# Kernel optimization log

Hardware: AMD Instinct MI355X
Metric: run time of the kernel (lower is better)

Reference implementation:

```python
import jax
import jax.numpy as jnp
from jax import lax

D_MODEL = 2048
BATCH = 1
SEQ = 8192
DEPTH = 2

MEM_LEN = 256
HEAD_DIM = 128
N_MIX_HEADS = D_MODEL // HEAD_DIM
MEM_HEADS = 4
MEM_W = MEM_HEADS * HEAD_DIM
ATTN_GROUPS = ((128, 1), (512, 4), (2048, 16))
ATTN_HEADS = N_MIX_HEADS - MEM_HEADS
HEADS_PER_GROUP = ATTN_HEADS // len(ATTN_GROUPS)
ATTN_W = ATTN_HEADS * HEAD_DIM
ATTN_OUT_W = HEADS_PER_GROUP * HEAD_DIM
BLK = 128
SGU_GROUPS = ATTN_HEADS
SGU_GROUP_DIM = HEAD_DIM
SGU_W = SGU_GROUPS * SGU_GROUP_DIM
SGU_CHUNK = 128
ROT_DIM = HEAD_DIM // 4
ROPE_THETA = 500000.0
FFN_HIDDEN = ((8 * D_MODEL // 3 + 255) // 256) * 256
NORM_EPS = 1e-6
LN_EPS = 1e-5
NEG_INF = -1e30


def _rms_norm(x, g):
    xf = x.astype(jnp.float32)
    y = xf * lax.rsqrt(jnp.mean(xf * xf, axis=-1, keepdims=True) + NORM_EPS)
    return (y * g.astype(jnp.float32)).astype(x.dtype)


def _layer_norm(x, g, b):
    xf = x.astype(jnp.float32)
    mu = jnp.mean(xf, axis=-1, keepdims=True)
    var = jnp.mean(jnp.square(xf - mu), axis=-1, keepdims=True)
    y = (xf - mu) * lax.rsqrt(var + LN_EPS)
    return (y * g.astype(jnp.float32) + b.astype(jnp.float32)).astype(x.dtype)


def _partial_rotary(t, positions):
    half = ROT_DIM // 2
    inv_freq = ROPE_THETA ** (-jnp.arange(half, dtype=jnp.float32) / half)
    ang = positions.astype(jnp.float32)[:, :, None] * inv_freq
    cos = jnp.cos(ang)[:, :, None, :]
    sin = jnp.sin(ang)[:, :, None, :]
    tf = t.astype(jnp.float32)
    x1 = tf[..., :half]
    x2 = tf[..., half:ROT_DIM]
    rot = jnp.concatenate([x1 * cos - x2 * sin, x2 * cos + x1 * sin, tf[..., ROT_DIM:]], axis=-1)
    return rot.astype(t.dtype)


def _dilated_group(q, k, v, window, dilation):
    b, s, h, dh = q.shape
    n_back = window // dilation
    span = dilation * BLK
    sp = -(-s // span) * span
    length = sp // dilation
    nb = length // BLK

    def to_blocks(t):
        t = jnp.pad(t, ((0, 0), (0, sp - s), (0, 0), (0, 0)))
        t = t.reshape(b, length, dilation, h, dh).transpose(0, 2, 3, 1, 4)
        return t.reshape(b, dilation, h, nb, BLK, dh)

    def with_prev(t):
        prev = jnp.pad(t[:, :, :, :-1], ((0, 0), (0, 0), (0, 0), (1, 0), (0, 0), (0, 0)))
        return jnp.concatenate([prev, t], axis=4)

    qb = to_blocks(q)
    kb = with_prev(to_blocks(k))
    vb = with_prev(to_blocks(v))
    logits = jnp.einsum('brhnqd,brhnkd->brhnqk', qb, kb,
                        preferred_element_type=jnp.float32) * (dh ** -0.5)
    qi = jnp.arange(BLK)[:, None]
    ki = jnp.arange(2 * BLK)[None, :]
    dist = BLK + qi - ki
    band = (dist >= 0) & (dist <= n_back)
    first = (jnp.arange(nb) == 0)[:, None, None]
    mask = band[None] & (jnp.logical_not(first) | (ki >= BLK)[None])
    logits = jnp.where(mask, logits, NEG_INF)
    lse = jax.nn.logsumexp(logits, axis=-1)
    p = jnp.exp(logits - lse[..., None])
    out = jnp.einsum('brhnqk,brhnkd->brhnqd', p.astype(v.dtype), vb)
    out = out.reshape(b, dilation, h, length, dh).transpose(0, 3, 1, 2, 4).reshape(b, sp, h, dh)[:, :s]
    lse = lse.reshape(b, dilation, h, length).transpose(0, 3, 1, 2).reshape(b, sp, h)[:, :s]
    return out, lse


def _dilated_attention_mixer(h, positions, w_in):
    b, s, _ = h.shape
    proj = h @ w_in
    q, k, v, q_mem = jnp.split(proj, [ATTN_W, 2 * ATTN_W, 3 * ATTN_W], axis=-1)
    q = _partial_rotary(q.reshape(b, s, ATTN_HEADS, HEAD_DIM), positions)
    k = _partial_rotary(k.reshape(b, s, ATTN_HEADS, HEAD_DIM), positions)
    v = v.reshape(b, s, ATTN_HEADS, HEAD_DIM)
    outs, lses = [], []
    for g, (window, dilation) in enumerate(ATTN_GROUPS):
        sl = slice(g * HEADS_PER_GROUP, (g + 1) * HEADS_PER_GROUP)
        o, l = _dilated_group(q[:, :, sl], k[:, :, sl], v[:, :, sl], window, dilation)
        outs.append(o)
        lses.append(l)
    w = jax.nn.softmax(jnp.stack(lses, axis=0), axis=0)
    merged = jnp.einsum('gbsh,gbshd->bshd', w.astype(v.dtype), jnp.stack(outs, axis=0))
    return merged.reshape(b, s, ATTN_OUT_W), q_mem


def _spatial_gating_mixer(h, w_in, ln_g, ln_b, w_spatial, b_spatial):
    b, s, _ = h.shape
    proj = h @ w_in
    u, v, q_mem = jnp.split(proj, [SGU_W, 2 * SGU_W], axis=-1)
    u = jax.nn.gelu(u)
    v = _layer_norm(jax.nn.gelu(v), ln_g, ln_b)
    v = v.reshape(b, s // SGU_CHUNK, SGU_CHUNK, SGU_GROUPS, SGU_GROUP_DIM)
    causal = jnp.tril(jnp.ones((SGU_CHUNK, SGU_CHUNK), dtype=bool))
    w_s = jnp.where(causal[None], w_spatial, 0.0).astype(v.dtype)
    mixed = jnp.einsum('gts,bnsgc->bntgc', w_s, v) + b_spatial.T[None, None, :, :, None]
    return u * mixed.reshape(b, s, SGU_W), q_mem


def _memory_attention(q_mem, mem_n, w_mem_kv):
    b, s, _ = q_mem.shape
    kv = mem_n @ w_mem_kv
    k, v = jnp.split(kv, 2, axis=-1)
    q = q_mem.reshape(b, s, MEM_HEADS, HEAD_DIM)
    k = k.reshape(b, -1, MEM_HEADS, HEAD_DIM)
    v = v.reshape(b, -1, MEM_HEADS, HEAD_DIM)
    logits = jnp.einsum('bshd,bmhd->bhsm', q, k,
                        preferred_element_type=jnp.float32) * (HEAD_DIM ** -0.5)
    p = jax.nn.softmax(logits, axis=-1)
    out = jnp.einsum('bhsm,bmhd->bshd', p.astype(v.dtype), v)
    return out.reshape(b, s, MEM_W)


def _swiglu(h, w_gate, w_up, w_down):
    return (jax.nn.silu(h @ w_gate) * (h @ w_up)) @ w_down


def setup_inputs(seed: int = 0) -> dict:
    key = jax.random.key(seed)
    ks = jax.random.split(key, 24)
    n_a = (DEPTH + 1) // 2
    n_b = DEPTH // 2

    def dense(k, shape, fan_in):
        return jax.random.normal(k, shape, jnp.float32) * (fan_in ** -0.5)

    def gain(k, shape):
        return 1.0 + 0.02 * jax.random.normal(k, shape, jnp.float32)

    def small(k, shape):
        return 0.02 * jax.random.normal(k, shape, jnp.float32)

    x = jax.random.normal(ks[0], (BATCH, SEQ, D_MODEL), jnp.float32)
    mem = jax.random.normal(ks[1], (BATCH, MEM_LEN, D_MODEL), jnp.float32)
    offset = jax.random.randint(ks[2], (BATCH, 1), 0, 4096, dtype=jnp.int32)
    positions = offset + jnp.arange(SEQ, dtype=jnp.int32)[None, :]
    return {
        'x': x,
        'mem': mem,
        'positions': positions,
        'mix_norm': gain(ks[3], (DEPTH, D_MODEL)),
        'mem_norm': gain(ks[4], (DEPTH, D_MODEL)),
        'w_mem_kv': dense(ks[5], (DEPTH, D_MODEL, 2 * MEM_W), D_MODEL),
        'ffn_norm': gain(ks[6], (DEPTH, D_MODEL)),
        'w_gate': dense(ks[7], (DEPTH, D_MODEL, FFN_HIDDEN), D_MODEL),
        'w_up': dense(ks[8], (DEPTH, D_MODEL, FFN_HIDDEN), D_MODEL),
        'w_down': dense(ks[9], (DEPTH, FFN_HIDDEN, D_MODEL), FFN_HIDDEN),
        'attn_w_in': dense(ks[10], (n_a, D_MODEL, 3 * ATTN_W + MEM_W), D_MODEL),
        'attn_w_out': dense(ks[11], (n_a, ATTN_OUT_W + MEM_W, D_MODEL), ATTN_OUT_W + MEM_W),
        'sgu_w_in': dense(ks[12], (n_b, D_MODEL, 2 * SGU_W + MEM_W), D_MODEL),
        'sgu_ln_g': gain(ks[13], (n_b, SGU_W)),
        'sgu_ln_b': small(ks[14], (n_b, SGU_W)),
        'sgu_w_spatial': dense(ks[15], (n_b, SGU_GROUPS, SGU_CHUNK, SGU_CHUNK), SGU_CHUNK),
        'sgu_b_spatial': gain(ks[16], (n_b, SGU_GROUPS, SGU_CHUNK)),
        'sgu_w_out': dense(ks[17], (n_b, SGU_W + MEM_W, D_MODEL), SGU_W + MEM_W),
        'final_norm': gain(ks[18], (D_MODEL,)),
    }


def reference(x, mem, positions, mix_norm, mem_norm, w_mem_kv, ffn_norm, w_gate, w_up, w_down,
              attn_w_in, attn_w_out, sgu_w_in, sgu_ln_g, sgu_ln_b, sgu_w_spatial, sgu_b_spatial,
              sgu_w_out, final_norm):
    for i in range(DEPTH):
        j = i // 2
        h = _rms_norm(x, mix_norm[i])
        if i % 2 == 0:
            mix_out, q_mem = _dilated_attention_mixer(h, positions, attn_w_in[j])
            w_out = attn_w_out[j]
        else:
            mix_out, q_mem = _spatial_gating_mixer(h, sgu_w_in[j], sgu_ln_g[j], sgu_ln_b[j],
                                                   sgu_w_spatial[j], sgu_b_spatial[j])
            w_out = sgu_w_out[j]
        mem_out = _memory_attention(q_mem, _rms_norm(mem, mem_norm[i]), w_mem_kv[i])
        x = x + jnp.concatenate([mix_out, mem_out], axis=-1) @ w_out
        x = x + _swiglu(_rms_norm(x, ffn_norm[i]), w_gate[i], w_up[i], w_down[i])
    return _rms_norm(x, final_norm)
```

## Files before the change

kernel.hip:

```cpp
#include <hip/hip_runtime.h>
#include <hip/hip_cooperative_groups.h>
#include <cstdio>
#include <cstddef>
namespace cg = cooperative_groups;

#define LAS __attribute__((address_space(3)))
typedef unsigned short bf16_t;
typedef short bf16x8 __attribute__((ext_vector_type(8)));
typedef short bf16x4 __attribute__((ext_vector_type(4)));
typedef float f32x4 __attribute__((ext_vector_type(4)));
typedef float f32x2 __attribute__((ext_vector_type(2)));
typedef unsigned u32x4 __attribute__((ext_vector_type(4)));
typedef unsigned u32x2 __attribute__((ext_vector_type(2)));

constexpr int SEQ = 8192, DM = 2048, FF = 5632;
constexpr int NIN0 = 5120, NIN1 = 3584;
constexpr int LDS_CTL = 140288;
constexpr int LDS_BYTES = LDS_CTL + 16;

constexpr size_t O_BAR = 0;
constexpr size_t BAR_BYTES = 16384;
constexpr size_t O_WIN0 = O_BAR + BAR_BYTES;
constexpr size_t O_WOUT0 = O_WIN0 + (size_t)5120 * 2048 * 2;
constexpr size_t O_WIN1 = O_WOUT0 + (size_t)2048 * 1024 * 2;
// ... 281 lines not shown
          asm volatile("" : "+v"(fr_e), "+v"(fq_e));
          E(acc, cur, wr, wc, fr_e, fq_e); }
        if (!has_next) break;
#pragma unroll
        for (int a = 0; a < 2; ++a)
#pragma unroll
            for (int b = 0; b < 2; ++b)
#pragma unroll
                for (int m = 0; m < 4; ++m)
#pragma unroll
                    for (int n = 0; n < 2; ++n) acc[a][b][m][n] = (f32x4){0.f, 0.f, 0.f, 0.f};
        cur = nxt; cA = nA; cB = nB; ++ui;
        if constexpr (ALIGN_EPI) { if (wr == 1) PG8_BAR; }
    }
    PG8_WAIT_V(0);
    if constexpr (!ALIGN_EPI) { if (wr == 0) PG8_BAR; }
    PG8_BAR;
#undef PG8_SA
#undef PG8_SB
#undef PG8_STAGE
#undef PG8_LDA
#undef PG8_LDB
#undef PG8_MMA
#undef PG8_WAIT_V
#undef PG8_WAIT_L
#undef PG8_BAR
#undef PG8_SCHED
}
}

constexpr int CV_PREP = 11456, CV_S7 = 13696, CV_S5 = 18176, CV_S1 = 20992, CV_END = 23808;
struct TileDesc { const float* src; bf16_t* dst; const float* gk; int N, K; };
__device__ __forceinline__ TileDesc tile_make(const float* W, int K, int N, bf16_t* WT, int mode, int r, const float* gain) {
    const int nblk = N >> 6, kb = r / nblk, nb = r - kb * nblk, n0 = nb * 64, k0 = kb * 64;
    int drow0 = n0;
    if (mode) drow0 = 256 * (n0 >> 7) + (n0 & 127) + (mode == 2 ? 128 : 0);
    TileDesc d; d.src = W + (size_t)k0 * N + n0; d.dst = WT + (size_t)drow0 * K + k0; d.gk = gain ? gain + k0 : nullptr; d.N = N; d.K = K; return d;
}
__device__ __forceinline__ TileDesc tile_decode(const Params __attribute__((address_space(4)))* pp, unsigned char* ws, int it) {
    constexpr int TG = 2816;
    int r = it;
    if (r < 2560) return tile_make(pp->attn_w_in, 2048, 5120, (bf16_t*)(ws + O_WIN0), 0, r, nullptr); r -= 2560;
    if (r < 512) return tile_make(pp->attn_w_out, 1024, 2048, (bf16_t*)(ws + O_WOUT0), 0, r, nullptr); r -= 512;
    if (r < 1024) { const int l = r >> 9; return tile_make(pp->w_mem_kv + (size_t)l * 2048 * 1024, 2048, 1024, (bf16_t*)(ws + O_WKV) + (size_t)l * 1024 * 2048, 0, r & 511, nullptr); } r -= 1024;
    if (r < TG) return tile_make(pp->w_gate, 2048, 5632, (bf16_t*)(ws + O_WGU), 1, r, pp->ffn_norm); r -= TG;
    if (r < TG) return tile_make(pp->w_up, 2048, 5632, (bf16_t*)(ws + O_WGU), 2, r, pp->ffn_norm); r -= TG;
    if (r < TG) return tile_make(pp->w_up + (size_t)2048 * 5632, 2048, 5632, (bf16_t*)(ws + O_WGU) + (size_t)11264 * 2048, 2, r, pp->ffn_norm + DM); r -= TG;
    if (r < TG) return tile_make(pp->w_gate + (size_t)2048 * 5632, 2048, 5632, (bf16_t*)(ws + O_WGU) + (size_t)11264 * 2048, 1, r, pp->ffn_norm + DM); r -= TG;
    if (r < 1792) return tile_make(pp->sgu_w_in, 2048, 3584, (bf16_t*)(ws + O_WIN1), 0, r, pp->mix_norm + DM); r -= 1792;
    if (r < 1024) return tile_make(pp->sgu_w_out, 2048, 2048, (bf16_t*)(ws + O_WOUT1), 0, r, nullptr); r -= 1024;
    if (r < TG) return tile_make(pp->w_down, 5632, 2048, (bf16_t*)(ws + O_WDN), 0, r, nullptr); r -= TG;
    return tile_make(pp->w_down + (size_t)5632 * 2048, 5632, 2048, (bf16_t*)(ws + O_WDN) + (size_t)2048 * 5632, 0, r, nullptr);
}
__device__ __forceinline__ void tile_load(const TileDesc& d, f32x4 (&v)[16], int lane) {
    const float* p = d.src + (size_t)(lane >> 4) * d.N + 4 * (lane & 15);
#pragma unroll
    for (int i = 0; i < 16; ++i) v[i] = *(const f32x4*)(p + (size_t)(4 * i) * d.N);
}
__device__ __forceinline__ void tile_store(const TileDesc& d, const f32x4 (&v)[16], LAS float* scr, int lane) {
    const int r4 = lane >> 4, c4 = lane & 15;
#pragma unroll
    for (int i = 0; i < 16; ++i) {
        const float gg = d.gk ? d.gk[4 * i + r4] : 1.0f;
        LAS float* q = scr + (4 * i + r4) * 65 + 4 * c4;
        q[0] = v[i].x * gg; q[1] = v[i].y * gg; q[2] = v[i].z * gg; q[3] = v[i].w * gg;
    }
    LDS_WAIT();
    const int c = lane & 7;
#pragma unroll
    for (int j = 0; j < 8; ++j) {
        const int n = (lane >> 3) + 8 * j; const LAS float* s = scr + (8 * c) * 65 + n;
        u32x4 o; o.x = cvt_pk_bf16(s[0 * 65], s[1 * 65]); o.y = cvt_pk_bf16(s[2 * 65], s[3 * 65]); o.z = cvt_pk_bf16(s[4 * 65], s[5 * 65]); o.w = cvt_pk_bf16(s[6 * 65], s[7 * 65]);
        *(u32x4*)(d.dst + (size_t)n * d.K + 8 * c) = o;
    }
    LDS_WAIT();
}
__device__ __forceinline__ void convert_tiles(const Params __attribute__((address_space(4)))* pp, unsigned char* ws, int lo, int hi, int w0, int nw, LAS float* scr, int lane) {
    int it = lo + w0;
    if (it >= hi) return;
    TileDesc d0 = tile_decode(pp, ws, it);
    f32x4 v[16], vn[16];
    tile_load(d0, v, lane);
    for (;;) {
        const int it1 = it + nw; const bool has = it1 < hi;
        TileDesc d1 = d0;
        if (has) { d1 = tile_decode(pp, ws, it1); tile_load(d1, vn, lane); }
        tile_store(d0, v, scr, lane);
        if (!has) break;
#pragma unroll
        for (int i = 0; i < 16; ++i) v[i] = vn[i];
        d0 = d1; it = it1;
    }
}
__device__ __forceinline__ void rms_row(const float* xrow, const float* g, bf16_t* obf, float* of32, int lane) {
    const f32x4* xr = (const f32x4*)xrow + lane; const f32x4* gr = (const f32x4*)g + lane;
    f32x4 v[8]; float s = 0.f;
#pragma unroll
    for (int j = 0; j < 8; ++j) { v[j] = xr[64 * j]; s += (v[j].x * v[j].x + v[j].y * v[j].y) + (v[j].z * v[j].z + v[j].w * v[j].w); }
    const float rstd = rsqrtf(wave_sum(s) * (1.0f / 2048.0f) + 1e-6f);
    if (obf) {
        u32x2* o8 = (u32x2*)obf + lane;
#pragma unroll
        for (int j = 0; j < 8; ++j) { const f32x4 gg = gr[64 * j]; const f32x4 o = v[j] * rstd * gg; u32x2 w; w.x = cvt_pk_bf16(o.x, o.y); w.y = cvt_pk_bf16(o.z, o.w); o8[64 * j] = w; }
    } else {
        f32x4* o16 = (f32x4*)of32 + lane;
#pragma unroll
        for (int j = 0; j < 8; ++j) { const f32x4 gg = gr[64 * j]; o16[64 * j] = v[j] * rstd * gg; }
    }
}

constexpr int KS_PITCH = 272, VT_PITCH = 528, VT_OFF = 256 * KS_PITCH;
struct HalfRegs { u32x4 k[4]; u32x4 va[2], vb[2]; };
__device__ __forceinline__ void half_fetch(HalfRegs& h, const bf16_t* kp, const bf16_t* vp, unsigned kvs, int tid) {
    const int wid = tid >> 6, lane = tid & 63;
    { const int ch = tid & 15, r0 = tid >> 4;
#pragma unroll
      for (int i = 0; i < 4; ++i) h.k[i] = *(const u32x4*)(kp + (size_t)(r0 + 32 * i) * kvs + 8 * ch); }
    { const int cl = lane & 3, pair = (lane >> 2) + 16 * (wid & 3);
      const bf16_t* v0 = vp + (size_t)(2 * pair) * kvs;
#pragma unroll
      for (int i = 0; i < 2; ++i) { const int c = cl + 4 * ((wid >> 2) + 2 * i); h.va[i] = *(const u32x4*)(v0 + 8 * c); h.vb[i] = *(const u32x4*)(v0 + kvs + 8 * c); } }
}
__device__ __forceinline__ void half_commit(const HalfRegs& h, LAS unsigned char* lds, int slot, int tid) {
    const int wid = tid >> 6, lane = tid & 63;
    LAS unsigned char* Ks = lds + slot * (128 * KS_PITCH);
    LAS unsigned char* Vt = lds + VT_OFF + slot * 256;
    { const int ch = tid & 15, r0 = tid >> 4;
#pragma unroll
      for (int i = 0; i < 4; ++i) *(LAS u32x4*)(Ks + (r0 + 32 * i) * KS_PITCH + ch * 16) = h.k[i]; }
    { const int cl = lane & 3, pair = (lane >> 2) + 16 * (wid & 3);
#pragma unroll
      for (int i = 0; i < 2; ++i) { const int c = cl + 4 * ((wid >> 2) + 2 * i); const u32x4 a = h.va[i], b = h.vb[i];
          LAS unsigned char* dst = Vt + (8 * c) * VT_PITCH + 4 * pair;
          *(LAS unsigned*)(dst + 0 * VT_PITCH) = (a.x & 0xffffu) | (b.x << 16);
          *(LAS unsigned*)(dst + 1 * VT_PITCH) = (a.x >> 16) | (b.x & 0xffff0000u);
          *(LAS unsigned*)(dst + 2 * VT_PITCH) = (a.y & 0xffffu) | (b.y << 16);
          *(LAS unsigned*)(dst + 3 * VT_PITCH) = (a.y >> 16) | (b.y & 0xffff0000u);
          *(LAS unsigned*)(dst + 4 * VT_PITCH) = (a.z & 0xffffu) | (b.z << 16);
          *(LAS unsigned*)(dst + 5 * VT_PITCH) = (a.z >> 16) | (b.z & 0xffff0000u);
          *(LAS unsigned*)(dst + 6 * VT_PITCH) = (a.w & 0xffffu) | (b.w << 16);
          *(LAS unsigned*)(dst + 7 * VT_PITCH) = (a.w >> 16) | (b.w & 0xffff0000u); } }
}
__device__ __forceinline__ void q_fetch(bf16x8 (&qf)[4], const bf16_t* qp, unsigned qs, int tid) {
    const int wid = tid >> 6, lane = tid & 63, l15 = lane & 15, quad = lane >> 4;
    const bf16_t* qrow = qp + (size_t)(16 * wid + l15) * qs + 8 * quad;
#pragma unroll
    for (int ks = 0; ks < 4; ++ks) qf[ks] = *(const bf16x8*)(qrow + 32 * ks);
}
__device__ __forceinline__ void attn_compute(LAS unsigned char* lds, const bf16x8 (&qf)[4], int p, bf16_t* op, unsigned os, float* lp, unsigned ls, bool masked, bool first, int tid) {
    const int wid = __builtin_amdgcn_readfirstlane(tid >> 6), lane = tid & 63, l15 = lane & 15, quad = lane >> 4;
    LAS unsigned char* Ks = lds;
    LAS unsigned char* Vt = lds + VT_OFF;
    f32x4 s[16];
#pragma unroll
    for (int kt = 0; kt < 16; ++kt) {
        f32x4 a = (f32x4){0.f, 0.f, 0.f, 0.f};
        if (!masked || (kt >= wid && kt <= wid + 8)) {
            const int pt = (kt + 8 * p) & 15;
#pragma unroll
            for (int ks = 0; ks < 4; ++ks) { const bf16x8 kf = *(const LAS bf16x8*)(Ks + (16 * pt + l15) * KS_PITCH + ks * 64 + quad * 16);
                a = __builtin_amdgcn_mfma_f32_16x16x32_bf16(kf, qf[ks], a, 0, 0, 0); }
        }
        s[kt] = a;
    }
    constexpr float SC = 0.08838834764831845f * 1.4426950408889634f;
    const int qi = 16 * wid + l15;
    float mx = -3.0e38f;
#pragma unroll
    for (int kt = 0; kt < 16; ++kt)
#pragma unroll
        for (int j = 0; j < 4; ++j) { const int key = 16 * kt + 4 * quad + j;
            const bool ok = !masked || (key >= qi && key <= qi + 128 && (!first || key >= 128));
            const float v = ok ? s[kt][j] * SC : -1.0e30f; s[kt][j] = v; mx = fmaxf(mx, v); }
    mx = fmaxf(mx, __shfl_xor(mx, 16)); mx = fmaxf(mx, __shfl_xor(mx, 32));
    float sum = 0.f;
#pragma unroll
    for (int kt = 0; kt < 16; ++kt)
#pragma unroll
        for (int j = 0; j < 4; ++j) { const float pp_ = __builtin_amdgcn_exp2f(s[kt][j] - mx); s[kt][j] = pp_; sum += pp_; }
    sum += __shfl_xor(sum, 16); sum += __shfl_xor(sum, 32);
    bf16x8 pb[8];
#pragma unroll
    for (int t = 0; t < 8; ++t) { u32x4 w; w.x = cvt_pk_bf16(s[2 * t][0], s[2 * t][1]); w.y = cvt_pk_bf16(s[2 * t][2], s[2 * t][3]);
        w.z = cvt_pk_bf16(s[2 * t + 1][0], s[2 * t + 1][1]); w.w = cvt_pk_bf16(s[2 * t + 1][2], s[2 * t + 1][3]); pb[t] = __builtin_bit_cast(bf16x8, w); }
    const float inv = 1.0f / sum;
    bf16_t* orow = op + (size_t)qi * os + 4 * quad;
#pragma unroll
    for (int dt = 0; dt < 8; ++dt) {
        f32x4 a = (f32x4){0.f, 0.f, 0.f, 0.f};
#pragma unroll
        for (int t = 0; t < 8; ++t) {
            if (!masked || (2 * t + 1 >= wid && 2 * t <= wid + 8)) {
                const int pt = (t + 4 * p) & 7;
                const LAS unsigned char* vr = Vt + (16 * dt + l15) * VT_PITCH + (32 * pt + 4 * quad) * 2;
                const u32x2 lo = *(const LAS u32x2*)vr, hi = *(const LAS u32x2*)(vr + 32);
                u32x4 w; w.x = lo.x; w.y = lo.y; w.z = hi.x; w.w = hi.y;
                a = __builtin_amdgcn_mfma_f32_16x16x32_bf16(__builtin_bit_cast(bf16x8, w), pb[t], a, 0, 0, 0);
            }
        }
        u32x2 w; w.x = cvt_pk_bf16(a[0] * inv, a[1] * inv); w.y = cvt_pk_bf16(a[2] * inv, a[3] * inv);
        *(u32x2*)(orow + 16 * dt) = w;
    }
    if (lp && quad == 0) lp[(size_t)qi * ls] = (mx + __log2f(sum)) * 0.6931471805599453f;
}
__device__ __forceinline__ void attn_run(LAS unsigned char* lds, int n0, int nit, const bf16_t* qp, unsigned qbs, unsigned qs, const bf16_t* kp, const bf16_t* vp, unsigned kbs, unsigned kvs,
                                         bf16_t* op, unsigned obs, unsigned os, float* lp, unsigned lbs, unsigned ls, bool masked, int tid) {
    HalfRegs hr; bf16x8 qf[4];
    __syncthreads();
    {
        HalfRegs h2;
        if (kbs == 0) {
            half_fetch(hr, kp, vp, kvs, tid); half_fetch(h2, kp + (size_t)128 * kvs, vp + (size_t)128 * kvs, kvs, tid);
            q_fetch(qf, qp + (size_t)n0 * qbs, qs, tid);
            half_commit(hr, lds, 0, tid); half_commit(h2, lds, 1, tid);
        } else {
            const int mprev = n0 > 0 ? n0 - 1 : 0;
            half_fetch(hr, kp + (size_t)mprev * kbs, vp + (size_t)mprev * kbs, kvs, tid); half_fetch(h2, kp + (size_t)n0 * kbs, vp + (size_t)n0 * kbs, kvs, tid);
            q_fetch(qf, qp + (size_t)n0 * qbs, qs, tid);
            half_commit(hr, lds, (n0 - 1) & 1, tid); half_commit(h2, lds, n0 & 1, tid);
        }
    }
    __syncthreads();
#pragma unroll 1
    for (int j = 0; j < nit; ++j) {
        const int n = n0 + j; const bool more = j + 1 < nit;
        if (more && kbs != 0) half_fetch(hr, kp + (size_t)(n + 1) * kbs, vp + (size_t)(n + 1) * kbs, kvs, tid);
        attn_compute(lds, qf, kbs == 0 ? 0 : ((n - 1) & 1), op + (size_t)n * obs, os, lp ? lp + (size_t)n * lbs : nullptr, ls, masked, masked && n == 0, tid);
        if (more) {
            __syncthreads();
            q_fetch(qf, qp + (size_t)(n + 1) * qbs, qs, tid);
            if (kbs != 0) half_commit(hr, lds, (n + 1) & 1, tid);
            __syncthreads();
        }
    }
}

struct SguRegs { u32x4 a[2], b[2]; int st[4]; bf16x8 wf[4]; };
__device__ __forceinline__ void sgu_fetch(SguRegs& R, const bf16_t* proj, const u64* stats, const bf16_t* wsp, int n, int g, int tid) {
    const int wid = tid >> 6, lane = tid & 63, l15 = lane & 15, quad = lane >> 4;
    { const bf16_t* wrow = wsp + (size_t)g * 16384 + (size_t)(16 * wid + l15) * 128 + 8 * quad;
#pragma unroll
      for (int ks = 0; ks < 4; ++ks) R.wf[ks] = *(const bf16x8*)(wrow + 32 * ks); }
    const int cl = lane & 3, pair = (lane >> 2) + 16 * (wid & 3);
    const int row0 = 128 * n + 2 * pair;
#pragma unroll
    for (int k = 0; k < 4; ++k) R.st[k] = ((const int*)stats)[2 * row0 + k];
    const bf16_t* v0 = proj + (size_t)row0 * NIN1 + 1536 + 128 * g;
#pragma unroll
    for (int i = 0; i < 2; ++i) { const int c = cl + 4 * ((wid >> 2) + 2 * i); R.a[i] = *(const u32x4*)(v0 + 8 * c); R.b[i] = *(const u32x4*)(v0 + NIN1 + 8 * c); }
}
__device__ __forceinline__ void sgu_commit(const SguRegs& R, LAS unsigned char* lds, const float* lng, const float* lnb, int g, int tid) {
    const int wid = tid >> 6, lane = tid & 63;
    LAS unsigned char* Vt = lds + VT_OFF;
    const int cl = lane & 3, pair = (lane >> 2) + 16 * (wid & 3);
    const float s0 = (float)R.st[0] * (1.0f / 65536.0f), q0 = (float)R.st[1] * (1.0f / 65536.0f), s1 = (float)R.st[2] * (1.0f / 65536.0f), q1 = (float)R.st[3] * (1.0f / 65536.0f);
    const float mu0 = s0 * (1.0f / 1536.0f), mu1 = s1 * (1.0f / 1536.0f);
    const float rs0 = rsqrtf(fmaxf(q0 * (1.0f / 1536.0f) - mu0 * mu0, 0.f) + 1e-5f), rs1 = rsqrtf(fmaxf(q1 * (1.0f / 1536.0f) - mu1 * mu1, 0.f) + 1e-5f);
#pragma unroll
    for (int i = 0; i < 2; ++i) { const int c = cl + 4 * ((wid >> 2) + 2 * i);
        const u32x4 a = R.a[i], b = R.b[i];
        const f32x4 g0 = *(const f32x4*)(lng + 128 * g + 8 * c), g1 = *(const f32x4*)(lng + 128 * g + 8 * c + 4);
        const f32x4 b0 = *(const f32x4*)(lnb + 128 * g + 8 * c), b1 = *(const f32x4*)(lnb + 128 * g + 8 * c + 4);
        const unsigned aw[4] = {a.x, a.y, a.z, a.w}, bw[4] = {b.x, b.y, b.z, b.w};
        const float gg[8] = {g0.x, g0.y, g0.z, g0.w, g1.x, g1.y, g1.z, g1.w}, bb[8] = {b0.x, b0.y, b0.z, b0.w, b1.x, b1.y, b1.z, b1.w};
        LAS unsigned char* dst = Vt + (8 * c) * VT_PITCH + 4 * pair;
#pragma unroll
        for (int e = 0; e < 8; ++e) {
            const float xa = (e & 1) ? bf_hi(aw[e >> 1]) : bf_lo(aw[e >> 1]);
            const float xb = (e & 1) ? bf_hi(bw[e >> 1]) : bf_lo(bw[e >> 1]);
            const float ya = (xa - mu0) * rs0 * gg[e] + bb[e], yb = (xb - mu1) * rs1 * gg[e] + bb[e];
            *(LAS unsigned*)(dst + e * VT_PITCH) = cvt_pk_bf16(ya, yb);
        } }
}
__device__ __forceinline__ void sgu_compute(const bf16x8 (&wf)[4], LAS unsigned char* lds, const bf16_t* proj, const float* bsp, bf16_t* cat, int n, int g, int tid) {
    const int wid = __builtin_amdgcn_readfirstlane(tid >> 6), lane = tid & 63, l15 = lane & 15, quad = lane >> 4;
    LAS unsigned char* Vt = lds + VT_OFF;
    const int t = 16 * wid + l15;
    const float bias = bsp[g * 128 + t];
    const size_t grow = (size_t)(128 * n + t);
    const bf16_t* urow = proj + grow * NIN1 + 128 * g + 4 * quad;
    bf16_t* orow = cat + grow * 2048 + 128 * g + 4 * quad;
    u32x2 uu[8];
#pragma unroll
    for (int ct = 0; ct < 8; ++ct) uu[ct] = *(const u32x2*)(urow + 16 * ct);
#pragma unroll
    for (int ct = 0; ct < 8; ++ct) {
        f32x4 a = (f32x4){0.f, 0.f, 0.f, 0.f};
#pragma unroll
        for (int ks = 0; ks < 4; ++ks) {
            if (32 * ks <= 16 * wid + 15) {
                const bf16x8 vf = *(const LAS bf16x8*)(Vt + (16 * ct + l15) * VT_PITCH + ks * 64 + quad * 16);
                a = __builtin_amdgcn_mfma_f32_16x16x32_bf16(vf, wf[ks], a, 0, 0, 0);
            }
        }
        u32x2 w; w.x = cvt_pk_bf16((a[0] + bias) * bf_lo(uu[ct].x), (a[1] + bias) * bf_hi(uu[ct].x)); w.y = cvt_pk_bf16((a[2] + bias) * bf_lo(uu[ct].y), (a[3] + bias) * bf_hi(uu[ct].y));
        *(u32x2*)(orow + 16 * ct) = w;
    }
}
__device__ __forceinline__ void sgu_run(LAS unsigned char* lds, const bf16_t* proj, const u64* stats, const float* lng, const float* lnb, const bf16_t* wsp, const float* bsp, bf16_t* cat,
                                        int it0, int stride, int nit, int tid) {
    SguRegs R;
    sgu_fetch(R, proj, stats, wsp, it0 / 12, it0 % 12, tid);
#pragma unroll 1
    for (int j = 0; j < nit; ++j) {
        const int it = it0 + j * stride, n = it / 12, g = it - 12 * n;
        __syncthreads();
        sgu_commit(R, lds, lng, lnb, g, tid);
        bf16x8 wf[4];
#pragma unroll
        for (int ks = 0; ks < 4; ++ks) wf[ks] = R.wf[ks];
        __syncthreads();
        if (j + 1 < nit) { const int itn = it + stride; sgu_fetch(R, proj, stats, wsp, itn / 12, itn % 12, tid); }
        sgu_compute(wf, lds, proj, bsp, cat, n, g, tid);
    }
}

#define XB_TMO      128
#define XB_XCNT(j)  (256  + 64 * (j))
#define XB_XSUB(j)  (1280 + 64 * (j))
#define XB_XGEN(j)  (2304 + 64 * (j))
#define XB_TOP      3328
#define XB_TOPGEN   3392
#define XCD_BAR_WORDS 3456
#define XB_SPIN_CAP (1u << 18)
__device__ __forceinline__ unsigned xb_ld(unsigned* p)              { return __hip_atomic_load(p, __ATOMIC_RELAXED, __HIP_MEMORY_SCOPE_AGENT); }
__device__ __forceinline__ unsigned xb_add(unsigned* p, unsigned v) { return __hip_atomic_fetch_add(p, v, __ATOMIC_RELAXED, __HIP_MEMORY_SCOPE_AGENT); }
__device__ __forceinline__ unsigned xb_xcc_id() { return (unsigned)__builtin_amdgcn_s_getreg((3 << 11) | 20) & 0xFu; }
#define XB_SPIN(cond, bar) do { unsigned _sp = 0; while (cond) { __builtin_amdgcn_s_sleep(1); \
    if ((++_sp & 255u) == 0u) { if (xb_ld(&(bar)[XB_TMO])) break; if (_sp > XB_SPIN_CAP) { atomicAdd(&(bar)[XB_TMO], 1u); break; } } } } while (0)
struct XcdBarrier { unsigned* bar; unsigned x; volatile LAS unsigned* st; };
__device__ __forceinline__ XcdBarrier xcd_barrier_post(unsigned* bar, volatile LAS unsigned* st) {
    XcdBarrier b; b.bar = bar; b.x = xb_xcc_id(); b.st = st;
    if (threadIdx.x == 0) (void)xb_add(&bar[XB_XCNT(b.x)], 1u);
    return b;
}
__device__ __forceinline__ void xcd_barrier_complete(unsigned* bar, unsigned x, unsigned& nloc, unsigned& nx) {
    const unsigned G = gridDim.x * gridDim.y * gridDim.z;
    unsigned sum, cnt, mine, sp = 0u;
    for (;;) {
        sum = 0u; cnt = 0u; mine = 0u;
#pragma unroll
        for (unsigned j = 0; j < 16; ++j) { const unsigned c = xb_ld(&bar[XB_XCNT(j)]); sum += c; cnt += (c > 0u) ? 1u : 0u; mine = (j == x) ? c : mine; }
        if (sum == G) break;
        __builtin_amdgcn_s_sleep(1);
        if ((++sp & 255u) == 0u) { if (xb_ld(&bar[XB_TMO])) break; if (sp > XB_SPIN_CAP) { atomicAdd(&bar[XB_TMO], 1u); break; } }
    }
    nloc = mine > 0u ? mine : 1u; nx = cnt > 0u ? cnt : 1u;
}
__device__ __forceinline__ void xcd_barrier(const XcdBarrier& b) {
    asm volatile("s_waitcnt vmcnt(0)" ::: "memory");
    __syncthreads();
    if (threadIdx.x == 0) {
        unsigned* bar = b.bar;
        __builtin_amdgcn_s_waitcnt(0);
        unsigned nloc = b.st[0], nx = b.st[1];
        if (nloc == 0u) { xcd_barrier_complete(bar, b.x, nloc, nx); b.st[0] = nloc; b.st[1] = nx; }
        const unsigned old = xb_add(&bar[XB_XSUB(b.x)], 1u);
        const unsigned gen = old / nloc;
        if (old + 1u == (gen + 1u) * nloc) {
            __builtin_amdgcn_fence(__ATOMIC_RELEASE, "agent");
            asm volatile("s_waitcnt vmcnt(0)" ::: "memory");
            const unsigned og = xb_add(&bar[XB_TOP], 1u);
            const unsigned tg = og / nx;
            if (og + 1u == (tg + 1u) * nx) xb_add(&bar[XB_TOPGEN], 1u);
            else XB_SPIN(xb_ld(&bar[XB_TOPGEN]) == tg, bar);
            __builtin_amdgcn_fence(__ATOMIC_ACQUIRE, "agent");
            xb_add(&bar[XB_XGEN(b.x)], 1u);
            asm volatile("s_waitcnt vmcnt(0)" ::: "memory");
        } else {
            XB_SPIN(xb_ld(&bar[XB_XGEN(b.x)]) == gen, bar);
            __builtin_amdgcn_fence(__ATOMIC_ACQUIRE, "agent");
            asm volatile("s_waitcnt vmcnt(0)" ::: "memory");
        }
    }
    __syncthreads();
}

enum { K_PREP = 0, K_GEMM_BF = 1, K_MIX = 2, K_MERGE = 3, K_GEMM_RES = 4, K_NORM = 5, K_GEMM_GU = 6 };
constexpr unsigned long long KINDS = 0x0ull | (1ull << 4) | (2ull << 8) | (3ull << 12) | (4ull << 16) | (6ull << 20) | (4ull << 24) | (1ull << 28) | (2ull << 32) | (4ull << 36) |
                                     (6ull << 40) | (4ull << 44) | (5ull << 48);
constexpr int NSTEPS = 13;
#ifndef ENMASK
#define ENMASK 0x7f
#endif
#ifndef REP_MASK
#define REP_MASK 0
#endif
#ifndef SYNC_REP
#define SYNC_REP 1
#endif

__global__ void __launch_bounds__(512, 2) fwd_megakernel(Params p) {
    extern __shared__ __attribute__((aligned(16))) unsigned char lds_raw[];
    LAS unsigned char* lds = (LAS unsigned char*)lds_raw;
    cg::grid_group grid = cg::this_grid();
    const int G = gridDim.x, bid = blockIdx.x;
    if (threadIdx.x < 4) ((LAS unsigned*)(lds + LDS_CTL))[threadIdx.x] = 0u;
    __syncthreads();
    if (p.ws == nullptr) grid.sync();
    const XcdBarrier xbar = xcd_barrier_post((unsigned*)(p.ws + O_BAR), (volatile LAS unsigned*)(lds + LDS_CTL));
#pragma unroll 1
    for (int step = 0; step < NSTEPS; ++step) {
        const int kind = (int)((KINDS >> (4 * step)) & 15ull);
        const int layer = (step >= 7) ? 1 : 0;
        const bool idem = (kind == K_PREP) || (kind == K_MIX) || (kind == K_MERGE) || (kind == K_NORM) || (kind == K_GEMM_GU) || (kind == K_GEMM_BF && layer == 0);
        const int nrep = (REP_MASK != 0 && ((REP_MASK >> kind) & 1) && idem) ? 2 : 1;
#pragma unroll 1
        for (int rep = 0; rep < nrep; ++rep) {
        int tid = threadIdx.x; asm volatile("" : "+v"(tid));
        const Params __attribute__((address_space(4)))* pp = (const Params __attribute__((address_space(4)))*)__builtin_amdgcn_kernarg_segment_ptr();
        asm volatile("" : "+s"(pp));
        unsigned char* ws = pp->ws;
        const int lane = tid & 63, wave = __builtin_amdgcn_readfirstlane(tid >> 6);
        bf16_t* WIN0 = (bf16_t*)(ws + O_WIN0); bf16_t* WOUT0 = (bf16_t*)(ws + O_WOUT0); bf16_t* WIN1 = (bf16_t*)(ws + O_WIN1); bf16_t* WOUT1 = (bf16_t*)(ws + O_WOUT1);
        bf16_t* WGU = (bf16_t*)(ws + O_WGU); bf16_t* WDN = (bf16_t*)(ws + O_WDN); bf16_t* WKV = (bf16_t*)(ws + O_WKV); bf16_t* WSP = (bf16_t*)(ws + O_WSP);
        bf16_t* H = (bf16_t*)(ws + O_H); bf16_t* AO = (bf16_t*)(ws + O_H); bf16_t* BIG = (bf16_t*)(ws + O_BIG); bf16_t* CAT = (bf16_t*)(ws + O_CAT);
        float* LSE = (float*)(ws + O_LSE); bf16_t* MEMN = (bf16_t*)(ws + O_MEMN); bf16_t* MEMKV = (bf16_t*)(ws + O_MEMKV); float* ROPE = (float*)(ws + O_ROPE); u64* STATS = (u64*)(ws + O_STATS); u64* SS = (u64*)(ws + O_SS);

        int cv_lo = 0, cv_hi = 0, cv_w0 = 0, cv_nw = 1;
        switch (kind) {
        case K_PREP: if constexpr ((ENMASK >> 0) & 1) {
            const int gw = bid * 8 + wave, NGW = G * 8;
            cv_lo = 0; cv_hi = CV_PREP; cv_w0 = gw; cv_nw = NGW;
            for (int m = gw; m < SEQ + 512; m += NGW) {
                if (m < SEQ) rms_row(pp->x + (size_t)m * DM, pp->mix_norm, H + (size_t)m * DM, nullptr, lane);
                else { const int mm = m - SEQ, l = mm >> 8, r = mm & 255; rms_row(pp->mem + (size_t)r * DM, pp->mem_norm + l * DM, MEMN + (size_t)mm * DM, nullptr, lane); }
            }
            const int gt = bid * 512 + tid, NGT = G * 512;
            for (int i = gt; i < SEQ * 16; i += NGT) {
                const int t = i >> 4, f = i & 15;
                const float inv = exp2f(-(float)f * 1.1832230355827609f);
                const float ang = (float)pp->pos[t] * inv;
                const float k = rintf(ang * 0.15915494309189535f);
                float r = fmaf(-k, 6.28125f, ang); r = fmaf(-k, 0.0019353071795864769f, r);
                ROPE[2 * i] = __cosf(r); ROPE[2 * i + 1] = __sinf(r);
            }
            for (int i = gt; i < SEQ * 6; i += NGT) STATS[i] = 0u;
            for (int i = gt; i < 12 * 128 * 128; i += NGT) { const int tt = (i >> 7) & 127, ss = i & 127; const float w = (ss <= tt) ? pp->sgu_w_spatial[i] : 0.f; WSP[i] = (bf16_t)(cvt_pk_bf16(w, 0.f) & 0xffffu); }
        } break;
        case K_GEMM_BF: if constexpr ((ENMASK >> 1) & 1) {
            const int nsub = layer ? 1 : 2;
#pragma unroll 1
            for (int sub = 0; sub < nsub; ++sub) {
                pg8::Gemm g; pg8::Order S; pg8::EpiBf E;
                if (layer == 0 && sub == 0) { g = pg8::Gemm{H, WIN0, SEQ, NIN0, DM}; S.init(SEQ, NIN0, G, bid, 0); E = pg8::EpiBf{BIG, NIN0, 12, 0, 0, 0, ROPE, STATS, nullptr}; }
                else if (layer == 0) { g = pg8::Gemm{MEMN, WKV, 512, 2048, DM}; S.init(512, 2048, G, bid, 1); E = pg8::EpiBf{MEMKV, 2048, 0, 0, 0, 0, ROPE, STATS, nullptr}; }
                else { g = pg8::Gemm{H, WIN1, SEQ, NIN1, DM}; S.init(SEQ, NIN1, G, bid, 0); E = pg8::EpiBf{BIG, NIN1, 0, 12, 6, 12, ROPE, STATS, SS + SEQ}; }
                pg8::gemm_phase<pg8::EpiBf>(lds, g, S, E);
            }
            if (rep == 0) {
                if (layer == 0) { if (bid >= 136) { cv_lo = CV_S5; cv_hi = CV_S1; cv_w0 = (bid - 136) * 8 + wave; cv_nw = (G - 136) * 8; } }
                else { if (bid >= 192) { cv_lo = CV_PREP; cv_hi = CV_S7; cv_w0 = (bid - 192) * 8 + wave; cv_nw = (G - 192) * 8; } }
            }
        } break;
        case K_MIX: if constexpr ((ENMASK >> 2) & 1) {
            if (layer == 0) {
                if (bid < 192) {
                    const int g = bid >> 6, rr = bid & 63, h = rr & 3, chain = rr >> 2;
                    const int d = (g == 0) ? 1 : ((g == 1) ? 4 : 16), rpr = 16 / d, r = chain / rpr, n0 = 4 * (chain - r * rpr);
                    const bf16_t* base = BIG + (size_t)r * NIN0 + (4 * g + h) * 128;
                    attn_run(lds, n0, 4, base, 128u * d * NIN0, (unsigned)d * NIN0, base + 1536, base + 3072, 128u * d * NIN0, (unsigned)d * NIN0,
                             AO + (size_t)g * SEQ * 512 + (size_t)r * 512 + h * 128, 128u * d * 512, (unsigned)d * 512,
                             LSE + (size_t)g * SEQ * 4 + (size_t)r * 4 + h, 128u * d * 4, (unsigned)d * 4, true, tid);
                } else {
                    const int mb = bid - 192, h = mb & 3, n0 = 4 * (mb >> 2);
                    const bf16_t* kv = MEMKV + h * 128;
                    attn_run(lds, n0, 4, BIG + 4608 + h * 128, 128u * NIN0, (unsigned)NIN0, kv, kv + 512, 0u, 2048u,
                             CAT + 512 + h * 128, 128u * 1024, 1024u, nullptr, 0u, 0u, false, tid);
                }
            } else {
                sgu_run(lds, BIG, STATS, pp->sgu_ln_g, pp->sgu_ln_b, WSP, pp->sgu_b_spatial, CAT, bid, G, 3, tid);
                { const int h = bid & 3, n = bid >> 2;
                  const bf16_t* kv = MEMKV + (size_t)256 * 2048 + 1024 + h * 128;
                  attn_run(lds, n, 1, BIG + 3072 + h * 128, 128u * NIN1, (unsigned)NIN1, kv, kv + 512, 0u, 2048u,
                           CAT + 1536 + h * 128, 128u * 2048, 2048u, nullptr, 0u, 0u, false, tid); }
            }
        } break;
        case K_MERGE: if constexpr ((ENMASK >> 3) & 1) {
            const int gt = bid * 512 + tid, NGT = G * 512;
#pragma unroll 1
            for (int i0 = gt; i0 < SEQ * 64; i0 += 4 * NGT) {
                float l0[4], l1[4], l2[4]; u32x4 a[4], b[4], c[4];
#pragma unroll
                for (int j = 0; j < 4; ++j) {
                    const int i = (i0 + j * NGT < SEQ * 64) ? i0 + j * NGT : i0;
                    const int t = i >> 6, rem = i & 63, h = rem >> 4, c8 = rem & 15;
                    l0[j] = LSE[(size_t)t * 4 + h]; l1[j] = LSE[(size_t)SEQ * 4 + t * 4 + h]; l2[j] = LSE[(size_t)2 * SEQ * 4 + t * 4 + h];
                    const size_t off = (size_t)t * 512 + h * 128 + c8 * 8;
                    a[j] = *(const u32x4*)(AO + off); b[j] = *(const u32x4*)(AO + (size_t)SEQ * 512 + off); c[j] = *(const u32x4*)(AO + (size_t)2 * SEQ * 512 + off);
                }
#pragma unroll
                for (int j = 0; j < 4; ++j) {
                    const int i = i0 + j * NGT;
                    if (i < SEQ * 64) {
                        const int t = i >> 6, rem = i & 63, h = rem >> 4, c8 = rem & 15;
                        const float m = fmaxf(l0[j], fmaxf(l1[j], l2[j]));
                        float w0 = __expf(l0[j] - m), w1 = __expf(l1[j] - m), w2 = __expf(l2[j] - m);
                        const float inv = 1.0f / (w0 + w1 + w2); w0 *= inv; w1 *= inv; w2 *= inv;
                        const u32x4 aa = a[j], bb = b[j], cc = c[j];
                        u32x4 o;
                        o.x = cvt_pk_bf16(w0 * bf_lo(aa.x) + w1 * bf_lo(bb.x) + w2 * bf_lo(cc.x), w0 * bf_hi(aa.x) + w1 * bf_hi(bb.x) + w2 * bf_hi(cc.x));
                        o.y = cvt_pk_bf16(w0 * bf_lo(aa.y) + w1 * bf_lo(bb.y) + w2 * bf_lo(cc.y), w0 * bf_hi(aa.y) + w1 * bf_hi(bb.y) + w2 * bf_hi(cc.y));
                        o.z = cvt_pk_bf16(w0 * bf_lo(aa.z) + w1 * bf_lo(bb.z) + w2 * bf_lo(cc.z), w0 * bf_hi(aa.z) + w1 * bf_hi(bb.z) + w2 * bf_hi(cc.z));
                        o.w = cvt_pk_bf16(w0 * bf_lo(aa.w) + w1 * bf_lo(bb.w) + w2 * bf_lo(cc.w), w0 * bf_hi(aa.w) + w1 * bf_hi(bb.w) + w2 * bf_hi(cc.w));
                        *(u32x4*)(CAT + (size_t)t * 1024 + h * 128 + c8 * 8) = o;
                    }
                }
            }
        } break;
        case K_GEMM_RES: if constexpr ((ENMASK >> 4) & 1) {
            pg8::Gemm g; pg8::EpiRes E{nullptr, H, SS};
            if (step == 4) { g = pg8::Gemm{CAT, WOUT0, SEQ, DM, 1024}; E.base32 = pp->x; }
            else if (step == 6) { g = pg8::Gemm{BIG, WDN, SEQ, DM, FF}; E.ss = SS + SEQ; }
            else if (step == 9) { g = pg8::Gemm{CAT, WOUT1, SEQ, DM, 2048}; E.ss = SS + 2 * SEQ; }
            else { g = pg8::Gemm{BIG, WDN + (size_t)2048 * 5632, SEQ, DM, FF}; E.ss = SS + 3 * SEQ; }
            pg8::Order S; S.init(SEQ, DM, G, bid, 0);
            pg8::gemm_phase<pg8::EpiRes>(lds, g, S, E);
        } break;
        case K_NORM: if constexpr ((ENMASK >> 5) & 1) {
            const int gw = bid * 8 + wave, NGW = G * 8;
            for (int m = gw; m < SEQ; m += NGW) {
                const float rstd = rsqrtf(fx_get(SS + 3 * SEQ + m) * (1.0f / 2048.0f) + 1e-6f);
                const u32x4* xr = (const u32x4*)(H + (size_t)m * DM) + lane; const f32x4* gr = (const f32x4*)pp->final_norm + 2 * lane; f32x4* orow = (f32x4*)(pp->out + (size_t)m * DM) + 2 * lane;
#pragma unroll
                for (int j = 0; j < 4; ++j) { const u32x4 w = xr[64 * j]; const f32x4 g0 = gr[128 * j], g1 = gr[128 * j + 1];
                    orow[128 * j] = (f32x4){bf_lo(w.x), bf_hi(w.x), bf_lo(w.y), bf_hi(w.y)} * rstd * g0; orow[128 * j + 1] = (f32x4){bf_lo(w.z), bf_hi(w.z), bf_lo(w.w), bf_hi(w.w)} * rstd * g1; }
            }
        } break;
        case K_GEMM_GU: if constexpr ((ENMASK >> 6) & 1) {
            pg8::Gemm g{H, WGU + (size_t)layer * 11264 * 2048, SEQ, 11264, DM};
            pg8::Order S; S.init(SEQ, 11264, G, bid, 0);
            pg8::EpiGU E{BIG, SS + (layer ? 2 * SEQ : 0)};
            pg8::gemm_phase<pg8::EpiGU>(lds, g, S, E);
            if (rep == 0 && bid >= 128) {
                if (layer == 0) { cv_lo = CV_S7; cv_hi = CV_S5; } else { cv_lo = CV_S1; cv_hi = CV_END; }
                cv_w0 = (bid - 128) * 8 + wave; cv_nw = (G - 128) * 8;
            }
        } break;
        default: break;
        }
        if (cv_hi > cv_lo) convert_tiles(pp, ws, cv_lo, cv_hi, cv_w0, cv_nw, (LAS float*)(lds + wave * 16640), lane);
        if (step + 1 < NSTEPS || rep + 1 < nrep) {
#pragma unroll 1
            for (int sr = 0; sr < SYNC_REP; ++sr) xcd_barrier(xbar);
        }
        }
    }
}

extern "C" void kernel_launch(void* const* d_in, const int* in_sizes, int n_in, void* d_out, int out_size, void* d_ws, size_t ws_size, hipStream_t stream) {
    static int grid_blocks = 0;
    if (grid_blocks == 0) {
        if (n_in != 19 || ws_size < WS_NEED || out_size != SEQ * DM) { fprintf(stderr, "kernel_launch: unexpected problem (n_in %d, ws %zu need %zu, out %d)\n", n_in, ws_size, (size_t)WS_NEED, out_size); grid_blocks = -1; return; }
        int dev = 0, cus = 0, per_cu = 0;
        (void)hipGetDevice(&dev);
        (void)hipDeviceGetAttribute(&cus, hipDeviceAttributeMultiprocessorCount, dev);
        if (hipFuncSetAttribute((const void*)fwd_megakernel, hipFuncAttributeMaxDynamicSharedMemorySize, LDS_BYTES) != hipSuccess) { fprintf(stderr, "kernel_launch: hipFuncSetAttribute failed\n"); grid_blocks = -1; return; }
        if (hipOccupancyMaxActiveBlocksPerMultiprocessor(&per_cu, (const void*)fwd_megakernel, 512, LDS_BYTES) != hipSuccess || per_cu < 1) { fprintf(stderr, "kernel_launch: occupancy query failed (%d)\n", per_cu); grid_blocks = -1; return; }
        grid_blocks = cus * 1;
    }
    if (grid_blocks < 0) return;
    Params p{};
    p.x = (const float*)d_in[0]; p.mem = (const float*)d_in[1]; p.pos = (const int*)d_in[2];
    p.mix_norm = (const float*)d_in[3]; p.mem_norm = (const float*)d_in[4]; p.w_mem_kv = (const float*)d_in[5]; p.ffn_norm = (const float*)d_in[6];
    p.w_gate = (const float*)d_in[7]; p.w_up = (const float*)d_in[8]; p.w_down = (const float*)d_in[9];
    p.attn_w_in = (const float*)d_in[10]; p.attn_w_out = (const float*)d_in[11]; p.sgu_w_in = (const float*)d_in[12]; p.sgu_ln_g = (const float*)d_in[13]; p.sgu_ln_b = (const float*)d_in[14];
    p.sgu_w_spatial = (const float*)d_in[15]; p.sgu_b_spatial = (const float*)d_in[16]; p.sgu_w_out = (const float*)d_in[17]; p.final_norm = (const float*)d_in[18];
    p.out = (float*)d_out; p.ws = (unsigned char*)d_ws;
    if (hipMemsetAsync(d_ws, 0, BAR_BYTES, stream) != hipSuccess) { fprintf(stderr, "kernel_launch: memset failed\n"); return; }
    void* args[] = {&p};
    hipError_t e = hipLaunchCooperativeKernel((const void*)fwd_megakernel, dim3(grid_blocks), dim3(512), args, LDS_BYTES, stream);
    if (e != hipSuccess) fprintf(stderr, "kernel_launch: cooperative launch failed: %s (grid %d)\n", hipGetErrorString(e), grid_blocks);
}
```

Baseline: 1.460 ms.

## Skip fully-masked attention tiles and flatten SGU/memory-attention work into one loop

```diff
diff --git a/kernel.hip b/kernel.hip
--- a/kernel.hip
+++ b/kernel.hip
@@ -457,10 +457,11 @@
     LAS unsigned char* Ks = lds;
     LAS unsigned char* Vt = lds + VT_OFF;
     f32x4 s[16];
+    const int qi = 16 * wid + l15;
 #pragma unroll
     for (int kt = 0; kt < 16; ++kt) {
         f32x4 a = (f32x4){0.f, 0.f, 0.f, 0.f};
-        if (!masked || (kt >= wid && kt <= wid + 8)) {
+        if (!masked || (kt >= wid && kt <= wid + 8 && (!first || kt >= 8))) {
             const int pt = (kt + 8 * p) & 15;
 #pragma unroll
             for (int ks = 0; ks < 4; ++ks) { const bf16x8 kf = *(const LAS bf16x8*)(Ks + (16 * pt + l15) * KS_PITCH + ks * 64 + quad * 16);
@@ -469,20 +470,27 @@
         s[kt] = a;
     }
     constexpr float SC = 0.08838834764831845f * 1.4426950408889634f;
-    const int qi = 16 * wid + l15;
     float mx = -3.0e38f;
 #pragma unroll
-    for (int kt = 0; kt < 16; ++kt)
-#pragma unroll
-        for (int j = 0; j < 4; ++j) { const int key = 16 * kt + 4 * quad + j;
-            const bool ok = !masked || (key >= qi && key <= qi + 128 && (!first || key >= 128));
-            const float v = ok ? s[kt][j] * SC : -1.0e30f; s[kt][j] = v; mx = fmaxf(mx, v); }
+    for (int kt = 0; kt < 16; ++kt) {
+        if (!masked || (kt >= wid && kt <= wid + 8 && (!first || kt >= 8))) {
+            if (masked && (kt == wid || kt == wid + 8)) {
+#pragma unroll
+                for (int j = 0; j < 4; ++j) { const int key = 16 * kt + 4 * quad + j; if (!(key >= qi && key <= qi + 128)) s[kt][j] = -1.0e30f; }
+            }
+            mx = fmaxf(mx, fmaxf(fmaxf(s[kt][0], s[kt][1]), fmaxf(s[kt][2], s[kt][3])));
+        }
+    }
     mx = fmaxf(mx, __shfl_xor(mx, 16)); mx = fmaxf(mx, __shfl_xor(mx, 32));
+    const float nb = -mx * SC;
     float sum = 0.f;
 #pragma unroll
-    for (int kt = 0; kt < 16; ++kt)
-#pragma unroll
-        for (int j = 0; j < 4; ++j) { const float pp_ = __builtin_amdgcn_exp2f(s[kt][j] - mx); s[kt][j] = pp_; sum += pp_; }
+    for (int kt = 0; kt < 16; ++kt) {
+        if (!masked || (kt >= wid && kt <= wid + 8 && (!first || kt >= 8))) {
+#pragma unroll
+            for (int j = 0; j < 4; ++j) { const float pp_ = __builtin_amdgcn_exp2f(fmaf(s[kt][j], SC, nb)); s[kt][j] = pp_; sum += pp_; }
+        }
+    }
     sum += __shfl_xor(sum, 16); sum += __shfl_xor(sum, 32);
     bf16x8 pb[8];
 #pragma unroll
@@ -506,7 +514,7 @@
         u32x2 w; w.x = cvt_pk_bf16(a[0] * inv, a[1] * inv); w.y = cvt_pk_bf16(a[2] * inv, a[3] * inv);
         *(u32x2*)(orow + 16 * dt) = w;
     }
-    if (lp && quad == 0) lp[(size_t)qi * ls] = (mx + __log2f(sum)) * 0.6931471805599453f;
+    if (lp && quad == 0) lp[(size_t)qi * ls] = (mx * SC + __log2f(sum)) * 0.6931471805599453f;
 }
 __device__ __forceinline__ void attn_run(LAS unsigned char* lds, int n0, int nit, const bf16_t* qp, unsigned qbs, unsigned qs, const bf16_t* kp, const bf16_t* vp, unsigned kbs, unsigned kvs,
                                          bf16_t* op, unsigned obs, unsigned os, float* lp, unsigned lbs, unsigned ls, bool masked, int tid) {
@@ -540,54 +548,42 @@
     }
 }
 
-struct SguRegs { u32x4 a[2], b[2]; int st[4]; bf16x8 wf[4]; };
-__device__ __forceinline__ void sgu_fetch(SguRegs& R, const bf16_t* proj, const u64* stats, const bf16_t* wsp, int n, int g, int tid) {
-    const int wid = tid >> 6, lane = tid & 63, l15 = lane & 15, quad = lane >> 4;
-    { const bf16_t* wrow = wsp + (size_t)g * 16384 + (size_t)(16 * wid + l15) * 128 + 8 * quad;
-#pragma unroll
-      for (int ks = 0; ks < 4; ++ks) R.wf[ks] = *(const bf16x8*)(wrow + 32 * ks); }
-    const int cl = lane & 3, pair = (lane >> 2) + 16 * (wid & 3);
-    const int row0 = 128 * n + 2 * pair;
-#pragma unroll
-    for (int k = 0; k < 4; ++k) R.st[k] = ((const int*)stats)[2 * row0 + k];
-    const bf16_t* v0 = proj + (size_t)row0 * NIN1 + 1536 + 128 * g;
-#pragma unroll
-    for (int i = 0; i < 2; ++i) { const int c = cl + 4 * ((wid >> 2) + 2 * i); R.a[i] = *(const u32x4*)(v0 + 8 * c); R.b[i] = *(const u32x4*)(v0 + NIN1 + 8 * c); }
-}
-__device__ __forceinline__ void sgu_commit(const SguRegs& R, LAS unsigned char* lds, const float* lng, const float* lnb, int g, int tid) {
-    const int wid = tid >> 6, lane = tid & 63;
-    LAS unsigned char* Vt = lds + VT_OFF;
-    const int cl = lane & 3, pair = (lane >> 2) + 16 * (wid & 3);
-    const float s0 = (float)R.st[0] * (1.0f / 65536.0f), q0 = (float)R.st[1] * (1.0f / 65536.0f), s1 = (float)R.st[2] * (1.0f / 65536.0f), q1 = (float)R.st[3] * (1.0f / 65536.0f);
-    const float mu0 = s0 * (1.0f / 1536.0f), mu1 = s1 * (1.0f / 1536.0f);
-    const float rs0 = rsqrtf(fmaxf(q0 * (1.0f / 1536.0f) - mu0 * mu0, 0.f) + 1e-5f), rs1 = rsqrtf(fmaxf(q1 * (1.0f / 1536.0f) - mu1 * mu1, 0.f) + 1e-5f);
-#pragma unroll
-    for (int i = 0; i < 2; ++i) { const int c = cl + 4 * ((wid >> 2) + 2 * i);
-        const u32x4 a = R.a[i], b = R.b[i];
-        const f32x4 g0 = *(const f32x4*)(lng + 128 * g + 8 * c), g1 = *(const f32x4*)(lng + 128 * g + 8 * c + 4);
-        const f32x4 b0 = *(const f32x4*)(lnb + 128 * g + 8 * c), b1 = *(const f32x4*)(lnb + 128 * g + 8 * c + 4);
-        const unsigned aw[4] = {a.x, a.y, a.z, a.w}, bw[4] = {b.x, b.y, b.z, b.w};
-        const float gg[8] = {g0.x, g0.y, g0.z, g0.w, g1.x, g1.y, g1.z, g1.w}, bb[8] = {b0.x, b0.y, b0.z, b0.w, b1.x, b1.y, b1.z, b1.w};
-        LAS unsigned char* dst = Vt + (8 * c) * VT_PITCH + 4 * pair;
-#pragma unroll
-        for (int e = 0; e < 8; ++e) {
-            const float xa = (e & 1) ? bf_hi(aw[e >> 1]) : bf_lo(aw[e >> 1]);
-            const float xb = (e & 1) ? bf_hi(bw[e >> 1]) : bf_lo(bw[e >> 1]);
-            const float ya = (xa - mu0) * rs0 * gg[e] + bb[e], yb = (xb - mu1) * rs1 * gg[e] + bb[e];
-            *(LAS unsigned*)(dst + e * VT_PITCH) = cvt_pk_bf16(ya, yb);
-        } }
-}
-__device__ __forceinline__ void sgu_compute(const bf16x8 (&wf)[4], LAS unsigned char* lds, const bf16_t* proj, const float* bsp, bf16_t* cat, int n, int g, int tid) {
+__device__ __forceinline__ void sgu_item(LAS unsigned char* lds, const bf16_t* proj, const u64* stats, const float* lng, const float* lnb,
+                                         const bf16_t* wsp, const float* bsp, bf16_t* cat, int n, int g, int tid) {
     const int wid = __builtin_amdgcn_readfirstlane(tid >> 6), lane = tid & 63, l15 = lane & 15, quad = lane >> 4;
     LAS unsigned char* Vt = lds + VT_OFF;
+    __syncthreads();
+    bf16x8 wf[4];
+    { const bf16_t* wrow = wsp + (size_t)g * 16384 + (size_t)(16 * wid + l15) * 128 + 8 * quad;
+#pragma unroll
+      for (int ks = 0; ks < 4; ++ks) wf[ks] = *(const bf16x8*)(wrow + 32 * ks); }
+    { const int cl = lane & 3, pair = (lane >> 2) + 16 * (wid & 3);
+      const int row0 = 128 * n + 2 * pair;
+      const f32x2 st0 = (f32x2){fs_get(stats + 2 * row0), fs_get(stats + 2 * row0 + 1)}, st1 = (f32x2){fs_get(stats + 2 * row0 + 2), fs_get(stats + 2 * row0 + 3)};
+      const float mu0 = st0.x * (1.0f / 1536.0f), mu1 = st1.x * (1.0f / 1536.0f);
+      const float rs0 = rsqrtf(fmaxf(st0.y * (1.0f / 1536.0f) - mu0 * mu0, 0.f) + 1e-5f), rs1 = rsqrtf(fmaxf(st1.y * (1.0f / 1536.0f) - mu1 * mu1, 0.f) + 1e-5f);
+      const bf16_t* v0 = proj + (size_t)row0 * NIN1 + 1536 + 128 * g;
+#pragma unroll
+      for (int i = 0; i < 2; ++i) { const int c = cl + 4 * ((wid >> 2) + 2 * i);
+          const u32x4 a = *(const u32x4*)(v0 + 8 * c), b = *(const u32x4*)(v0 + NIN1 + 8 * c);
+          const f32x4 g0 = *(const f32x4*)(lng + 128 * g + 8 * c), g1 = *(const f32x4*)(lng + 128 * g + 8 * c + 4);
+          const f32x4 b0 = *(const f32x4*)(lnb + 128 * g + 8 * c), b1 = *(const f32x4*)(lnb + 128 * g + 8 * c + 4);
+          const unsigned aw[4] = {a.x, a.y, a.z, a.w}, bw[4] = {b.x, b.y, b.z, b.w};
+          const float gg[8] = {g0.x, g0.y, g0.z, g0.w, g1.x, g1.y, g1.z, g1.w}, bb[8] = {b0.x, b0.y, b0.z, b0.w, b1.x, b1.y, b1.z, b1.w};
+          LAS unsigned char* dst = Vt + (8 * c) * VT_PITCH + 4 * pair;
+#pragma unroll
+          for (int e = 0; e < 8; ++e) {
+              const float xa = (e & 1) ? bf_hi(aw[e >> 1]) : bf_lo(aw[e >> 1]);
+              const float xb = (e & 1) ? bf_hi(bw[e >> 1]) : bf_lo(bw[e >> 1]);
+              const float ya = (xa - mu0) * rs0 * gg[e] + bb[e], yb = (xb - mu1) * rs1 * gg[e] + bb[e];
+              *(LAS unsigned*)(dst + e * VT_PITCH) = cvt_pk_bf16(ya, yb);
+          } } }
+    __syncthreads();
     const int t = 16 * wid + l15;
     const float bias = bsp[g * 128 + t];
     const size_t grow = (size_t)(128 * n + t);
     const bf16_t* urow = proj + grow * NIN1 + 128 * g + 4 * quad;
     bf16_t* orow = cat + grow * 2048 + 128 * g + 4 * quad;
-    u32x2 uu[8];
-#pragma unroll
-    for (int ct = 0; ct < 8; ++ct) uu[ct] = *(const u32x2*)(urow + 16 * ct);
 #pragma unroll
     for (int ct = 0; ct < 8; ++ct) {
         f32x4 a = (f32x4){0.f, 0.f, 0.f, 0.f};
@@ -598,25 +594,9 @@
                 a = __builtin_amdgcn_mfma_f32_16x16x32_bf16(vf, wf[ks], a, 0, 0, 0);
             }
         }
-        u32x2 w; w.x = cvt_pk_bf16((a[0] + bias) * bf_lo(uu[ct].x), (a[1] + bias) * bf_hi(uu[ct].x)); w.y = cvt_pk_bf16((a[2] + bias) * bf_lo(uu[ct].y), (a[3] + bias) * bf_hi(uu[ct].y));
+        const u32x2 uu = *(const u32x2*)(urow + 16 * ct);
+        u32x2 w; w.x = cvt_pk_bf16((a[0] + bias) * bf_lo(uu.x), (a[1] + bias) * bf_hi(uu.x)); w.y = cvt_pk_bf16((a[2] + bias) * bf_lo(uu.y), (a[3] + bias) * bf_hi(uu.y));
         *(u32x2*)(orow + 16 * ct) = w;
-    }
-}
-__device__ __forceinline__ void sgu_run(LAS unsigned char* lds, const bf16_t* proj, const u64* stats, const float* lng, const float* lnb, const bf16_t* wsp, const float* bsp, bf16_t* cat,
-                                        int it0, int stride, int nit, int tid) {
-    SguRegs R;
-    sgu_fetch(R, proj, stats, wsp, it0 / 12, it0 % 12, tid);
-#pragma unroll 1
-    for (int j = 0; j < nit; ++j) {
-        const int it = it0 + j * stride, n = it / 12, g = it - 12 * n;
-        __syncthreads();
-        sgu_commit(R, lds, lng, lnb, g, tid);
-        bf16x8 wf[4];
-#pragma unroll
-        for (int ks = 0; ks < 4; ++ks) wf[ks] = R.wf[ks];
-        __syncthreads();
-        if (j + 1 < nit) { const int itn = it + stride; sgu_fetch(R, proj, stats, wsp, itn / 12, itn % 12, tid); }
-        sgu_compute(wf, lds, proj, bsp, cat, n, g, tid);
     }
 }
 
@@ -774,11 +754,18 @@
                              CAT + 512 + h * 128, 128u * 1024, 1024u, nullptr, 0u, 0u, false, tid);
                 }
             } else {
-                sgu_run(lds, BIG, STATS, pp->sgu_ln_g, pp->sgu_ln_b, WSP, pp->sgu_b_spatial, CAT, bid, G, 3, tid);
-                { const int h = bid & 3, n = bid >> 2;
-                  const bf16_t* kv = MEMKV + (size_t)256 * 2048 + 1024 + h * 128;
-                  attn_run(lds, n, 1, BIG + 3072 + h * 128, 128u * NIN1, (unsigned)NIN1, kv, kv + 512, 0u, 2048u,
-                           CAT + 1536 + h * 128, 128u * 2048, 2048u, nullptr, 0u, 0u, false, tid); }
+#pragma unroll 1
+                for (int it = bid; it < 1024; it += G) {
+                    if (it >= 768) {
+                        const int rem = it - 768, h = rem & 3, n = rem >> 2;
+                        const bf16_t* kv = MEMKV + (size_t)256 * 2048 + 1024 + h * 128;
+                        attn_run(lds, n, 1, BIG + 3072 + h * 128, 128u * NIN1, (unsigned)NIN1, kv, kv + 512, 0u, 2048u,
+                                 CAT + 1536 + h * 128, 128u * 2048, 2048u, nullptr, 0u, 0u, false, tid);
+                    } else {
+                        const int g = it % 12, n = it / 12;
+                        sgu_item(lds, BIG, STATS, pp->sgu_ln_g, pp->sgu_ln_b, WSP, pp->sgu_b_spatial, CAT, n, g, tid);
+                    }
+                }
             }
         } break;
         case K_MERGE: if constexpr ((ENMASK >> 3) & 1) {
```

New measurement: 1.455 ms. Within noise of the previous version (-0.4%).
